# Kernel tuning notes

Measured on AMD Instinct MI355X. Metric: run time of the kernel, lower is better.

Reference implementation:

```python
import jax, jax.numpy as jnp
from jax import lax
import numpy as np

D_MODEL = 1024
BATCH = 8
SEQ = 4096
DEPTH = 1

MEM_LEN = 256
D_MIX = D_MODEL
DSA_HEADS = 8
DSA_HEAD_DIM = 64
IDX_HEADS = 8
IDX_DIM = 32
TOPK_MAX = 256
Q_BLOCK = 128
GLA_HEADS = 4
GLA_DK = 64
GLA_DV = 128
GLA_GATE_RANK = 16
GLA_GATE_TEMP = 16.0
GLA_CHUNK = 64
ROPE_THETA = 500000.0
ROPE_FRACTION = 4
XATTN_HEADS = 4
XATTN_HEAD_DIM = D_MODEL // XATTN_HEADS
PEER_N_KEYS = 128
PEER_N_EXPERTS = PEER_N_KEYS * PEER_N_KEYS
PEER_HEADS = 8
PEER_D_KEY = 256
PEER_TOPK = 16
PEER_BLOCK = 128
LN_EPS = 1e-5
RMS_EPS = 1e-6
DEEPNORM_ALPHA = (2.0 * DEPTH) ** 0.25
DEEPNORM_BETA = (8.0 * DEPTH) ** -0.25
IN_SPLITS = (
    DSA_HEADS * DSA_HEAD_DIM,
    DSA_HEADS * DSA_HEAD_DIM,
    DSA_HEADS * DSA_HEAD_DIM,
    IDX_HEADS * IDX_DIM,
    IDX_DIM,
    IDX_HEADS,
    GLA_HEADS * GLA_DK,
    GLA_HEADS * GLA_DK,
    GLA_HEADS * GLA_DV,
    GLA_GATE_RANK,
    GLA_HEADS * GLA_DV,
)
IN_IS_VALUE = (False, False, True, False, False, False, False, False, True, False, False)
IN_WIDTH = sum(IN_SPLITS)


def layer_norm(x, g, b):
    xf = x.astype(jnp.float32)
    mu = jnp.mean(xf, axis=-1, keepdims=True)
    var = jnp.mean(jnp.square(xf - mu), axis=-1, keepdims=True)
    return ((xf - mu) * lax.rsqrt(var + LN_EPS) * g.astype(jnp.float32) + b.astype(jnp.float32)).astype(x.dtype)


def rms_norm(x, g):
    xf = x.astype(jnp.float32)
    return xf * lax.rsqrt(jnp.mean(jnp.square(xf), axis=-1, keepdims=True) + RMS_EPS) * g.astype(jnp.float32)


def rotary_partial(x, positions):
    d = x.shape[-1]
    r = d // ROPE_FRACTION
    half = r // 2
    inv_freq = ROPE_THETA ** (-jnp.arange(half, dtype=jnp.float32) / half)
    ang = positions.astype(jnp.float32)[..., None] * inv_freq
    cos = jnp.cos(ang)[:, :, None, :]
    sin = jnp.sin(ang)[:, :, None, :]
    xf = x.astype(jnp.float32)
    x1, x2, x_pass = xf[..., :half], xf[..., half:r], xf[..., r:]
    out = jnp.concatenate([x1 * cos - x2 * sin, x2 * cos + x1 * sin, x_pass], axis=-1)
    return out.astype(x.dtype)


def dsa_attention(q, k, v, q_idx, k_idx, w_idx):
    B, S = q.shape[0], q.shape[1]
    n_sel = min(TOPK_MAX, S // 4)
    nb = S // Q_BLOCK

    def to_blocks(a):
        return jnp.moveaxis(a.reshape((B, nb, Q_BLOCK) + a.shape[2:]), 1, 0)

    k_idx_f = k_idx.astype(jnp.float32)
    key_pos = jnp.arange(S)
    b_ix = jnp.arange(B)[:, None, None]
    idx_scale = IDX_DIM ** -0.5
    w_scale = IDX_HEADS ** -0.5
    attn_scale = DSA_HEAD_DIM ** -0.5

    def block(args):
        blk, qb, qib, wb = args
        q_pos = blk * Q_BLOCK + jnp.arange(Q_BLOCK)
        causal = key_pos[None, :] <= q_pos[:, None]
        dots = jnp.einsum('bqhd,bsd->bqhs', qib.astype(jnp.float32), k_idx_f) * idx_scale
        score = jnp.einsum('bqh,bqhs->bqs', wb.astype(jnp.float32) * w_scale, jax.nn.relu(dots))
        score = jnp.where(causal[None], score, -jnp.inf)
        _, sel = lax.top_k(score, n_sel)
        valid = sel <= q_pos[None, :, None]
        k_sel = k[b_ix, sel]
        v_sel = v[b_ix, sel]
        logits = jnp.einsum('bqhd,bqkhd->bqhk', qb.astype(jnp.float32), k_sel.astype(jnp.float32)) * attn_scale
        logits = jnp.where(valid[:, :, None, :], logits, -jnp.inf)
        p = jax.nn.softmax(logits, axis=-1)
        return jnp.einsum('bqhk,bqkhd->bqhd', p.astype(v.dtype), v_sel)

    outs = lax.map(block, (jnp.arange(nb), to_blocks(q), to_blocks(q_idx), to_blocks(w_idx)))
    return jnp.moveaxis(outs, 0, 1).reshape(B, S, DSA_HEADS * DSA_HEAD_DIM)


def gla_chunked(q, k, v, log_a):
    B, S, H, dk = q.shape
    dv = v.shape[-1]
    C = GLA_CHUNK
    N = S // C

    def chunks(a):
        return a.astype(jnp.float32).reshape(B, N, C, H, a.shape[-1]).transpose(0, 3, 1, 2, 4)

    qc = chunks(q) * dk ** -0.5
    kc, vc, ac = chunks(k), chunks(v), chunks(log_a)
    bcum = jnp.cumsum(ac, axis=3)
    b_last = bcum[:, :, :, -1:, :]
    q_dec = qc * jnp.exp(bcum)
    k_inv = kc * jnp.exp(-bcum)
    k_to_end = kc * jnp.exp(b_last - bcum)
    causal = jnp.tril(jnp.ones((C, C), dtype=bool))
    attn = jnp.where(causal, jnp.einsum('bhncd,bhnsd->bhncs', q_dec, k_inv), 0.0)
    o_intra = jnp.einsum('bhncs,bhnse->bhnce', attn, vc)
    chunk_kv = jnp.einsum('bhnsd,bhnse->bhnde', k_to_end, vc)
    chunk_decay = jnp.exp(b_last[:, :, :, 0, :])

    def step(state, inp):
        decay, kv = inp
        return decay[..., None] * state + kv, state

    init = jnp.zeros((B, H, dk, dv), jnp.float32)
    _, prev = lax.scan(step, init, (jnp.moveaxis(chunk_decay, 2, 0), jnp.moveaxis(chunk_kv, 2, 0)))
    prev = jnp.moveaxis(prev, 0, 2)
    o_inter = jnp.einsum('bhncd,bhnde->bhnce', q_dec, prev)
    return (o_intra + o_inter).transpose(0, 2, 3, 1, 4).reshape(B, S, H, dv)


def hybrid_mixer(x, positions, w_in, gate_up, gate_bias, norm_g, w_out):
    B, S, _ = x.shape
    proj = jnp.einsum('bsd,de->bse', x, w_in)
    splits = np.cumsum(IN_SPLITS)[:-1].tolist()
    (q, k, v, q_idx, k_idx, w_idx, g_q, g_k, g_v, g_lr, g_r) = jnp.split(proj, splits, axis=-1)

    def heads(a, n):
        return a.reshape(B, S, n, a.shape[-1] // n)

    q = rotary_partial(heads(q, DSA_HEADS), positions)
    k = rotary_partial(heads(k, DSA_HEADS), positions)
    q_idx = rotary_partial(heads(q_idx, IDX_HEADS), positions)
    k_idx = rotary_partial(k_idx[:, :, None, :], positions)[:, :, 0, :]
    y_dsa = dsa_attention(q, k, heads(v, DSA_HEADS), q_idx, k_idx, w_idx)

    log_a = jax.nn.log_sigmoid((g_lr @ gate_up + gate_bias).astype(jnp.float32)) / GLA_GATE_TEMP
    o = gla_chunked(heads(g_q, GLA_HEADS), heads(g_k, GLA_HEADS), heads(g_v, GLA_HEADS),
                    log_a.reshape(B, S, GLA_HEADS, GLA_DK))
    o = rms_norm(o, norm_g).reshape(B, S, GLA_HEADS * GLA_DV).astype(x.dtype)
    y_gla = o * jax.nn.silu(g_r)

    y = jnp.concatenate([y_dsa, y_gla], axis=-1)
    return y @ w_out


def memory_cross_attention(x, mem, w_q, w_k, w_v, w_o):
    B, S, _ = x.shape
    M = mem.shape[1]
    q = (x @ w_q).reshape(B, S, XATTN_HEADS, XATTN_HEAD_DIM)
    k = (mem @ w_k).reshape(B, M, XATTN_HEADS, XATTN_HEAD_DIM)
    v = (mem @ w_v).reshape(B, M, XATTN_HEADS, XATTN_HEAD_DIM)
    logits = jnp.einsum('bshd,bmhd->bhsm', q.astype(jnp.float32), k.astype(jnp.float32)) * XATTN_HEAD_DIM ** -0.5
    p = jax.nn.softmax(logits, axis=-1).astype(v.dtype)
    o = jnp.einsum('bhsm,bmhd->bshd', p, v).reshape(B, S, D_MODEL)
    return o @ w_o


def peer(x, w_query, sub_keys_1, sub_keys_2, expert_down, expert_up):
    B, S, D = x.shape
    half = PEER_D_KEY // 2
    q = (x @ w_query).reshape(B, S, PEER_HEADS, PEER_D_KEY).astype(jnp.float32)
    s1 = jnp.einsum('bshd,nd->bshn', q[..., :half], sub_keys_1.astype(jnp.float32))
    s2 = jnp.einsum('bshd,nd->bshn', q[..., half:], sub_keys_2.astype(jnp.float32))
    v1, i1 = lax.top_k(s1, PEER_TOPK)
    v2, i2 = lax.top_k(s2, PEER_TOPK)
    n_cand = PEER_TOPK * PEER_TOPK
    cand = (v1[..., :, None] + v2[..., None, :]).reshape(B, S, PEER_HEADS, n_cand)
    cand_idx = (i1[..., :, None] * PEER_N_KEYS + i2[..., None, :]).reshape(B, S, PEER_HEADS, n_cand)
    top_s, pos = lax.top_k(cand, PEER_TOPK)
    experts = jnp.take_along_axis(cand_idx, pos, axis=-1)
    gates = jax.nn.softmax(top_s, axis=-1)

    T = B * S
    nb = T // PEER_BLOCK
    hk = PEER_HEADS * PEER_TOPK
    xb = x.reshape(nb, PEER_BLOCK, D)
    eb = experts.reshape(nb, PEER_BLOCK, hk)
    gb = gates.reshape(nb, PEER_BLOCK, hk)

    def block(args):
        xt, et, gt = args
        u = expert_down[et]
        act = jax.nn.gelu(jnp.einsum('td,tkd->tk', xt, u).astype(jnp.float32), approximate=False)
        vv = expert_up[et]
        return jnp.einsum('tk,tkd->td', (gt * act).astype(xt.dtype), vv)

    y = lax.map(block, (xb, eb, gb))
    return y.reshape(B, S, D)


def setup_inputs(seed: int = 0) -> dict:
    key = jax.random.key(seed)
    ks = jax.random.split(key, 24)
    f32 = jnp.float32
    nrm = lambda k, shape, scale: jax.random.normal(k, shape, f32) * scale
    col_scale = jnp.concatenate([jnp.full((n,), DEEPNORM_BETA if is_v else 1.0, f32)
                                 for n, is_v in zip(IN_SPLITS, IN_IS_VALUE)])
    return {
        "x": nrm(ks[0], (BATCH, SEQ, D_MODEL), 1.0),
        "positions": jnp.broadcast_to(jnp.arange(SEQ, dtype=jnp.int32)[None, :], (BATCH, SEQ)),
        "mem": nrm(ks[1], (BATCH, MEM_LEN, D_MODEL), 1.0),
        "w_in": nrm(ks[2], (DEPTH, D_MODEL, IN_WIDTH), D_MODEL ** -0.5) * col_scale,
        "gla_gate_up": nrm(ks[3], (DEPTH, GLA_GATE_RANK, GLA_HEADS * GLA_DK), GLA_GATE_RANK ** -0.5),
        "gla_gate_bias": nrm(ks[4], (DEPTH, GLA_HEADS * GLA_DK), 0.1),
        "gla_norm_g": 1.0 + nrm(ks[5], (DEPTH, GLA_DV), 0.01),
        "w_out": nrm(ks[6], (DEPTH, D_MIX, D_MODEL), D_MIX ** -0.5) * DEEPNORM_BETA,
        "ln_mix_g": 1.0 + nrm(ks[7], (DEPTH, D_MODEL), 0.01),
        "ln_mix_b": nrm(ks[8], (DEPTH, D_MODEL), 0.01),
        "xattn_w_q": nrm(ks[9], (DEPTH, D_MODEL, D_MODEL), D_MODEL ** -0.5),
        "xattn_w_k": nrm(ks[10], (DEPTH, D_MODEL, D_MODEL), D_MODEL ** -0.5),
        "xattn_w_v": nrm(ks[11], (DEPTH, D_MODEL, D_MODEL), D_MODEL ** -0.5) * DEEPNORM_BETA,
        "xattn_w_o": nrm(ks[12], (DEPTH, D_MODEL, D_MODEL), D_MODEL ** -0.5) * DEEPNORM_BETA,
        "ln_mem_g": 1.0 + nrm(ks[13], (DEPTH, D_MODEL), 0.01),
        "ln_mem_b": nrm(ks[14], (DEPTH, D_MODEL), 0.01),
        "peer_w_query": nrm(ks[15], (DEPTH, D_MODEL, PEER_HEADS * PEER_D_KEY), D_MODEL ** -0.5),
        "peer_sub_keys_1": nrm(ks[16], (DEPTH, PEER_N_KEYS, PEER_D_KEY // 2), (PEER_D_KEY // 2) ** -0.5),
        "peer_sub_keys_2": nrm(ks[17], (DEPTH, PEER_N_KEYS, PEER_D_KEY // 2), (PEER_D_KEY // 2) ** -0.5),
        "peer_expert_down": nrm(ks[18], (DEPTH, PEER_N_EXPERTS, D_MODEL), D_MODEL ** -0.5),
        "peer_expert_up": nrm(ks[19], (DEPTH, PEER_N_EXPERTS, D_MODEL), PEER_HEADS ** -0.5) * DEEPNORM_BETA,
        "ln_ffn_g": 1.0 + nrm(ks[20], (DEPTH, D_MODEL), 0.01),
        "ln_ffn_b": nrm(ks[21], (DEPTH, D_MODEL), 0.01),
    }


def reference(x, positions, mem, w_in, gla_gate_up, gla_gate_bias, gla_norm_g, w_out,
              ln_mix_g, ln_mix_b, xattn_w_q, xattn_w_k, xattn_w_v, xattn_w_o, ln_mem_g, ln_mem_b,
              peer_w_query, peer_sub_keys_1, peer_sub_keys_2, peer_expert_down, peer_expert_up,
              ln_ffn_g, ln_ffn_b):
# ... rest of the reference not shown
```

## Files before the change

### kernel.hip

```cpp
#include <hip/hip_runtime.h>
#include <hip/hip_cooperative_groups.h>
#include <cstdio>
#include <cmath>
namespace cg = cooperative_groups;

#define DI __device__ __forceinline__
typedef short bf16x8 __attribute__((ext_vector_type(8)));
typedef short bf16x4 __attribute__((ext_vector_type(4)));
typedef float f32x16 __attribute__((ext_vector_type(16)));
typedef float f32x4 __attribute__((ext_vector_type(4)));
typedef unsigned u32x4 __attribute__((ext_vector_type(4)));
typedef unsigned u32x2 __attribute__((ext_vector_type(2)));
typedef unsigned short u16;
typedef __bf16 bf2_t __attribute__((ext_vector_type(2)));
typedef float f2_t __attribute__((ext_vector_type(2)));

#define MFMA(a, b, c) __builtin_amdgcn_mfma_f32_32x32x16_bf16((a), (b), (c), 0, 0, 0)

constexpr int T_ = 32768;
constexpr int S_ = 4096;
constexpr int TMW = 2368;
constexpr int TM_Q = 0, TM_K = 512, TM_QI = 1024, TM_KI = 1280, TM_WI = 1312, TM_GLR = 1320, TM_GQ = 1344, TM_GK = 1600, TM_GR = 1856;
constexpr int PROJ_N = 3456;
constexpr float ALPHA = 1.189207115002721f;
// ... 1013 lines not shown
#pragma unroll
    for (int kt = 0; kt < 8; ++kt) Sx[kt] = zero16();
    const u16* qrow = qx + (((size_t)(b * 128 + qt) * 4 + h) * 16) * 512 + lane * 8;
    const u16* krow = mk + (((size_t)(b * 4 + h) * 8) * 16) * 512 + lane * 8;
#pragma unroll 2
    for (int ks = 0; ks < 16; ++ks) {
      bf16x8 qf = ldg8(qrow + ks * 512);
#pragma unroll
      for (int kt = 0; kt < 8; ++kt) Sx[kt] = MFMA(ldg8(krow + (kt * 16 + ks) * 512), qf, Sx[kt]);
    }
    float mx = -INFINITY;
#pragma unroll
    for (int kt = 0; kt < 8; ++kt)
#pragma unroll
      for (int i = 0; i < 16; ++i) mx = fmaxf(mx, Sx[kt][i]);
    mx = fmaxf(mx, __shfl_xor(mx, 32));
    float ls = 0.f;
    bf16x8 Pf[8][2];
#pragma unroll
    for (int kt = 0; kt < 8; ++kt) {
      float pv[16];
#pragma unroll
      for (int i = 0; i < 16; ++i) { pv[i] = __expf((Sx[kt][i] - mx) * 0.0625f); ls += pv[i]; }
#pragma unroll
      for (int s = 0; s < 2; ++s) Pf[kt][s] = pack8(pv[8 * s], pv[8 * s + 1], pv[8 * s + 2], pv[8 * s + 3], pv[8 * s + 4], pv[8 * s + 5], pv[8 * s + 6], pv[8 * s + 7]);
    }
    ls += __shfl_xor(ls, 32);
    const float inv = 1.f / ls;
#pragma unroll 1
    for (int dt = 0; dt < 8; ++dt) {
      f32x16 o = zero16();
      const u16* vrow = mv + ((((size_t)(b * 4 + h) * 8 + dt) * 8) * 2) * 512 + lane * 8;
#pragma unroll
      for (int kt = 0; kt < 8; ++kt)
#pragma unroll
        for (int s = 0; s < 2; ++s) o = MFMA(ldg8(vrow + (kt * 2 + s) * 512), Pf[kt][s], o);
#pragma unroll
      for (int g = 0; g < 4; ++g)
        st4bf(ox + (size_t)tok * 1024 + h * 256 + dt * 32 + 8 * g + 4 * lh, o[4 * g] * inv, o[4 * g + 1] * inv, o[4 * g + 2] * inv, o[4 * g + 3] * inv);
    }
  }
}

DI void peer_topk_item(const Params& p, int tt128, int head, char* smem) {
  float* sc = (float*)smem;
  float* topv = (float*)(smem + 132096);
  unsigned char* topi = (unsigned char*)(smem + 132096 + 16384);
  const u16* pq = (const u16*)(p.ws + OFF_QX);
  const u16* sk = (const u16*)(p.ws + OFF_SK);
  const int tid = threadIdx.x, lane = tid & 63, wave = tid >> 6, lr = lane & 31, lh = lane >> 5;
  const int tok0 = tt128 * 128;
  {
    const int half = wave >> 2, kt = wave & 3;
    bf16x8 af[8];
#pragma unroll
    for (int ks = 0; ks < 8; ++ks) af[ks] = ldg8(sk + (size_t)half * 16384 + (kt * 32 + lr) * 128 + ks * 16 + lh * 8);
#pragma unroll 1
    for (int tt = 0; tt < 4; ++tt) {
      f32x16 acc = zero16();
      const u16* brow = pq + (((((size_t)(tok0 >> 5) + tt) * 8 + head) * 2 + half) * 8) * 512 + lane * 8;
#pragma unroll
      for (int ks = 0; ks < 8; ++ks) acc = MFMA(af[ks], ldg8(brow + ks * 512), acc);
#pragma unroll
      for (int i = 0; i < 16; ++i) sc[(half * 128 + tt * 32 + lr) * 129 + kt * 32 + crow(i, lh)] = acc[i];
    }
  }
  __syncthreads();
  if (tid < 256) {
    float* row = sc + tid * 129;
    float gm[8]; int gi[8];
#pragma unroll
    for (int g = 0; g < 8; ++g) {
      float m = -INFINITY; int mi = g * 16;
#pragma unroll
      for (int j = 0; j < 16; ++j) { float v = row[g * 16 + j]; if (v > m) { m = v; mi = g * 16 + j; } }
      gm[g] = m; gi[g] = mi;
    }
#pragma unroll 1
    for (int r = 0; r < 16; ++r) {
      float best = gm[0]; int bg = 0; int bi = gi[0];
#pragma unroll
      for (int g = 1; g < 8; ++g) if (gm[g] > best) { best = gm[g]; bg = g; bi = gi[g]; }
      topv[tid * 16 + r] = best; topi[tid * 16 + r] = (unsigned char)bi;
      row[bi] = -INFINITY;
      float m = -INFINITY; int mi = bg * 16;
#pragma unroll
      for (int j = 0; j < 16; ++j) { float v = row[bg * 16 + j]; if (v > m) { m = v; mi = bg * 16 + j; } }
#pragma unroll
      for (int g = 0; g < 8; ++g) { gm[g] = (g == bg) ? m : gm[g]; gi[g] = (g == bg) ? mi : gi[g]; }
    }
  }
  __syncthreads();
  if (tid < 128) {
    const float* av = topv + tid * 16;
    const float* bv = topv + (128 + tid) * 16;
    const unsigned char* ai = topi + tid * 16;
    const unsigned char* bi_ = topi + (128 + tid) * 16;
    float cur[16]; int pp[16];
    const float b0 = bv[0];
#pragma unroll
    for (int i = 0; i < 16; ++i) { cur[i] = av[i] + b0; pp[i] = 0; }
    float sel[16]; int eid[16];
#pragma unroll
    for (int r = 0; r < 16; ++r) {
      float best = cur[0]; int bi = 0; int bj = pp[0];
#pragma unroll
      for (int i = 1; i < 16; ++i) if (cur[i] > best) { best = cur[i]; bi = i; bj = pp[i]; }
      sel[r] = best;
      eid[r] = (int)ai[bi] * 128 + (int)bi_[bj];
      const int nj = bj + 1;
      const float nv = (nj < 16) ? (av[bi] + bv[nj & 15]) : -INFINITY;
#pragma unroll
      for (int i = 0; i < 16; ++i) { cur[i] = (i == bi) ? nv : cur[i]; pp[i] = (i == bi) ? nj : pp[i]; }
    }
    float sum = 0.f;
    const float smax = sel[0];
#pragma unroll
    for (int r = 0; r < 16; ++r) { sel[r] = __expf(sel[r] - smax); sum += sel[r]; }
    const float inv = 1.f / sum;
    int* eo = (int*)(p.ws + OFF_EIDX) + (size_t)(tok0 + tid) * 128 + head * 16;
    float* go = (float*)(p.ws + OFF_GATE) + (size_t)(tok0 + tid) * 128 + head * 16;
#pragma unroll
    for (int r = 0; r < 16; ++r) { eo[r] = eid[r]; go[r] = sel[r] * inv; }
  }
  __syncthreads();
}

DI float dot2bf(unsigned a, unsigned b, float c) {
  return __builtin_amdgcn_fdot2_f32_bf16(__builtin_bit_cast(bf2_t, a), __builtin_bit_cast(bf2_t, b), c, false);
}

DI float reduce8(float (&part)[8], int lane) {
  float r4[4], r2[2], r1;
#pragma unroll
  for (int k = 0; k < 4; ++k) {
    float send = (lane & 1) ? part[2 * k] : part[2 * k + 1];
    float keep = (lane & 1) ? part[2 * k + 1] : part[2 * k];
    r4[k] = keep + __shfl_xor(send, 1);
  }
#pragma unroll
  for (int k = 0; k < 2; ++k) {
    float send = (lane & 2) ? r4[2 * k] : r4[2 * k + 1];
    float keep = (lane & 2) ? r4[2 * k + 1] : r4[2 * k];
    r2[k] = keep + __shfl_xor(send, 2);
  }
  {
    float send = (lane & 4) ? r2[0] : r2[1];
    float keep = (lane & 4) ? r2[1] : r2[0];
    r1 = keep + __shfl_xor(send, 4);
  }
  r1 += __shfl_xor(r1, 8);
  r1 += __shfl_xor(r1, 16);
  r1 += __shfl_xor(r1, 32);
  return r1;
}

DI void phase_peer_down(const Params& p) {
  const char* exd = p.ws + OFF_EXD;
  const float* esc = (const float*)(p.ws + OFF_ESC);
  const u16* hb = (const u16*)(p.ws + OFF_HB);
  const int* eidx = (const int*)(p.ws + OFF_EIDX);
  const float* gate = (const float*)(p.ws + OFF_GATE);
  float* coefw = (float*)(p.ws + OFF_COEF);
  const int lane = threadIdx.x & 63;
  const int gw = (blockIdx.x * blockDim.x + threadIdx.x) >> 6;
  const int nw = (gridDim.x * blockDim.x) >> 6;
#pragma unroll 1
  for (int tok = gw; tok < T_; tok += nw) {
    float x[16];
    {
      const u16* xr = hb + (size_t)tok * 1024 + lane * 16;
      u32x4 a = *reinterpret_cast<const u32x4*>(xr);
      u32x4 c = *reinterpret_cast<const u32x4*>(xr + 8);
#pragma unroll
      for (int w = 0; w < 4; ++w) { x[2 * w] = bflo(a[w]); x[2 * w + 1] = bfhi(a[w]); x[8 + 2 * w] = bflo(c[w]); x[8 + 2 * w + 1] = bfhi(c[w]); }
    }
#pragma unroll 1
    for (int half = 0; half < 2; ++half) {
      const size_t slot = (size_t)tok * 128 + half * 64 + lane;
      const int ev = eidx[slot];
      const float gv = gate[slot];
      float racc = 0.f, gacc = 0.f;
#pragma unroll 1
      for (int bi = 0; bi < 8; ++bi) {
        u32x4 dr[8];
#pragma unroll
        for (int k = 0; k < 8; ++k) {
          const int er = __builtin_amdgcn_readlane(ev, bi * 8 + k);
          dr[k] = *reinterpret_cast<const u32x4*>(exd + (size_t)er * 1024 + lane * 16);
        }
        const int pmine = bi * 8 + (lane & 7);
        const int emine = __shfl(ev, pmine);
        const float gsel = __shfl(gv, pmine);
        const float sd = esc[emine];
        const float su = esc[16384 + emine];
        float part[8];
#pragma unroll
        for (int k = 0; k < 8; ++k) {
          float a0 = 0.f, a1 = 0.f;
#pragma unroll
          for (int w = 0; w < 4; ++w) {
            f2_t lo = __builtin_amdgcn_cvt_pk_f32_fp8((int)dr[k][w], false);
            f2_t hi = __builtin_amdgcn_cvt_pk_f32_fp8((int)dr[k][w], true);
            a0 = fmaf(lo[0], x[4 * w], a0); a1 = fmaf(lo[1], x[4 * w + 1], a1);
            a0 = fmaf(hi[0], x[4 * w + 2], a0); a1 = fmaf(hi[1], x[4 * w + 3], a1);
          }
          part[k] = a0 + a1;
        }
        const float r1 = reduce8(part, lane) * sd;
        const bool mine = (lane >> 3) == bi;
        racc = mine ? r1 : racc; gacc = mine ? gsel * su : gacc;
      }
      const float act = 0.5f * racc * (1.f + erff(racc * 0.70710678118654752f));
      coefw[slot] = gacc * act;
    }
  }
}

DI void phase_peer_ffn(const Params& p) {
  const char* exu = p.ws + OFF_EXU;
  const float* h = (const float*)(p.ws + OFF_H);
  const int* eidx = (const int*)(p.ws + OFF_EIDX);
  const float* coefw = (const float*)(p.ws + OFF_COEF);
  const int lane = threadIdx.x & 63;
  const int gw = (blockIdx.x * blockDim.x + threadIdx.x) >> 6;
  const int nw = (gridDim.x * blockDim.x) >> 6;
  for (int tok = gw; tok < T_; tok += nw) {
    float yacc[16];
#pragma unroll
    for (int i = 0; i < 16; ++i) yacc[i] = 0.f;
    const int e_lo = eidx[(size_t)tok * 128 + lane];
    const int e_hi = eidx[(size_t)tok * 128 + 64 + lane];
    const float c_lo = coefw[(size_t)tok * 128 + lane];
    const float c_hi = coefw[(size_t)tok * 128 + 64 + lane];
#pragma unroll 1
    for (int eb = 0; eb < 8; ++eb) {
      const int ev = (eb < 4) ? e_lo : e_hi;
      const float cv = (eb < 4) ? c_lo : c_hi;
      const int lbase = (eb & 3) * 16;
      u32x4 ur[16];
#pragma unroll
      for (int k = 0; k < 16; ++k) {
        const int er = __builtin_amdgcn_readlane(ev, lbase + k);
        ur[k] = *reinterpret_cast<const u32x4*>(exu + (size_t)er * 1024 + lane * 16);
      }
#pragma unroll
      for (int k = 0; k < 16; ++k) {
        const float ck = __int_as_float(__builtin_amdgcn_readlane(__float_as_int(cv), lbase + k));
#pragma unroll
        for (int w = 0; w < 4; ++w) {
          f2_t lo = __builtin_amdgcn_cvt_pk_f32_fp8((int)ur[k][w], false);
          f2_t hi = __builtin_amdgcn_cvt_pk_f32_fp8((int)ur[k][w], true);
          yacc[4 * w] = fmaf(ck, lo[0], yacc[4 * w]);
          yacc[4 * w + 1] = fmaf(ck, lo[1], yacc[4 * w + 1]);
          yacc[4 * w + 2] = fmaf(ck, hi[0], yacc[4 * w + 2]);
          yacc[4 * w + 3] = fmaf(ck, hi[1], yacc[4 * w + 3]);
        }
      }
    }
    const float* xr = h + (size_t)tok * 1024 + lane * 16;
    float v[16];
#pragma unroll
    for (int c = 0; c < 4; ++c) {
      f32x4 t = *reinterpret_cast<const f32x4*>(xr + c * 4);
#pragma unroll
      for (int k = 0; k < 4; ++k) v[4 * c + k] = ALPHA * t[k] + yacc[4 * c + k];
    }
    float s = 0.f;
#pragma unroll
    for (int i = 0; i < 16; ++i) s += v[i];
    const float mean = wave_sum(s) * (1.f / 1024.f);
    float q = 0.f;
#pragma unroll
    for (int i = 0; i < 16; ++i) { float d = v[i] - mean; q += d * d; }
    const float rstd = rsqrtf(wave_sum(q) * (1.f / 1024.f) + 1e-5f);
    float* orow = p.out + (size_t)tok * 1024 + lane * 16;
#pragma unroll
    for (int c = 0; c < 4; ++c) {
      f32x4 gg = *reinterpret_cast<const f32x4*>(p.ln_ffn_g + lane * 16 + c * 4);
      f32x4 bb = *reinterpret_cast<const f32x4*>(p.ln_ffn_b + lane * 16 + c * 4);
      f32x4 o;
#pragma unroll
      for (int k = 0; k < 4; ++k) o[k] = (v[4 * c + k] - mean) * rstd * gg[k] + bb[k];
      *reinterpret_cast<f32x4*>(orow + c * 4) = o;
    }
  }
}

constexpr size_t OFF_BAR = 166 * MiB;
DI void gbar(unsigned* ctr, unsigned target) {
  asm volatile("s_waitcnt vmcnt(0)" ::: "memory");
  __syncthreads();
  if (threadIdx.x == 0) {
    __builtin_amdgcn_fence(__ATOMIC_RELEASE, "agent");
    asm volatile("s_waitcnt vmcnt(0)" ::: "memory");
    __hip_atomic_fetch_add(ctr, 1u, __ATOMIC_RELAXED, __HIP_MEMORY_SCOPE_AGENT);
    while (__hip_atomic_load(ctr, __ATOMIC_RELAXED, __HIP_MEMORY_SCOPE_AGENT) < target) __builtin_amdgcn_s_sleep(2);
    __builtin_amdgcn_fence(__ATOMIC_ACQUIRE, "agent");
    asm volatile("s_waitcnt vmcnt(0)" ::: "memory");
  }
  __syncthreads();
}

__global__ void __launch_bounds__(512) fwd_megakernel(Params p) {
  __shared__ __attribute__((aligned(1024))) char smem[155648];
  cg::grid_group grid = cg::this_grid();
  const int G = gridDim.x;
  char* ws = p.ws;
  unsigned* bar = (unsigned*)(ws + OFF_BAR);

  phase_prep(p, smem);
  grid.sync();

  phase_inproj(p, smem);
  gbar(bar, (unsigned)(1 * G));

  for (int k = 0; k * G < 1024; ++k) {
    int j = (k & 1) ? (G - 1 - (int)blockIdx.x) : (int)blockIdx.x;
    int idx = k * G + j;
    if (idx < 1024) dsa_thr_item(p, idx & 7, 127 - (idx >> 3), smem);
  }
  for (int it = blockIdx.x; it < 2048; it += G) gla_g1_item(p, it, smem);
  gbar(bar, (unsigned)(2 * G));

  for (int k = 0; k * G < 1024; ++k) {
    int j = (k & 1) ? (G - 1 - (int)blockIdx.x) : (int)blockIdx.x;
    int idx = k * G + j;
    if (idx < 1024) dsa_attn_item(p, idx & 7, 127 - (idx >> 3), smem);
  }
  gla_scan(p);
  gbar(bar, (unsigned)(3 * G));

  for (int it = blockIdx.x; it < 2048; it += G) gla_g3_item(p, it, smem);
  gbar(bar, (unsigned)(4 * G));

  phase_gemm<0>(p, (const u16*)(ws + OFF_XB), (const u16*)(ws + OFF_WOUT), 1024, p.x, (float*)(ws + OFF_H), nullptr, 0, smem);
  gbar(bar, (unsigned)(5 * G));
  phase_ln(p, (float*)(ws + OFF_H), (u16*)(ws + OFF_HB), p.ln_mix_g, p.ln_mix_b);
  gbar(bar, (unsigned)(6 * G));

  phase_gemm<2>(p, (const u16*)(ws + OFF_HB), (const u16*)(ws + OFF_WQ), 1024, nullptr, nullptr, (u16*)(ws + OFF_QX), 1024, smem);
  gbar(bar, (unsigned)(7 * G));
  phase_xattn(p);
  gbar(bar, (unsigned)(8 * G));
  phase_gemm<0>(p, (const u16*)(ws + OFF_OX), (const u16*)(ws + OFF_WO), 1024, (const float*)(ws + OFF_H), (float*)(ws + OFF_H), nullptr, 0, smem);
  gbar(bar, (unsigned)(9 * G));
  phase_ln(p, (float*)(ws + OFF_H), (u16*)(ws + OFF_HB), p.ln_mem_g, p.ln_mem_b);
  gbar(bar, (unsigned)(10 * G));

  phase_gemm<5>(p, (const u16*)(ws + OFF_HB), (const u16*)(ws + OFF_WPQ), 2048, nullptr, nullptr, (u16*)(ws + OFF_QX), 2048, smem);
  gbar(bar, (unsigned)(11 * G));
  for (int it = blockIdx.x; it < 2048; it += G) peer_topk_item(p, it >> 3, it & 7, smem);
  gbar(bar, (unsigned)(12 * G));
  phase_peer_down(p);
  gbar(bar, (unsigned)(13 * G));
  phase_peer_ffn(p);
}

extern "C" void kernel_launch(void* const* d_in, const int* in_sizes, int n_in,
                              void* d_out, int out_size, void* d_ws, size_t ws_size,
                              hipStream_t stream) {
  static int grid_blocks = 0;
  if (!grid_blocks) {
    int dev = 0, cus = 0, per_cu = 0;
    (void)hipGetDevice(&dev);
    (void)hipDeviceGetAttribute(&cus, hipDeviceAttributeMultiprocessorCount, dev);
    (void)hipOccupancyMaxActiveBlocksPerMultiprocessor(&per_cu, fwd_megakernel, 512, 0);
    if (per_cu > 1) per_cu = 1;
    grid_blocks = cus * per_cu;
    if (grid_blocks > 256) grid_blocks = 256;
    if (ws_size < 512 * MiB) fprintf(stderr, "workspace too small: %zu\n", ws_size);
  }
  Params p{};
  p.x = (const float*)d_in[0]; p.positions = (const int*)d_in[1]; p.mem = (const float*)d_in[2]; p.w_in = (const float*)d_in[3];
  p.gate_up = (const float*)d_in[4]; p.gate_bias = (const float*)d_in[5]; p.norm_g = (const float*)d_in[6]; p.w_out = (const float*)d_in[7];
  p.ln_mix_g = (const float*)d_in[8]; p.ln_mix_b = (const float*)d_in[9];
  p.wq = (const float*)d_in[10]; p.wk = (const float*)d_in[11]; p.wv = (const float*)d_in[12]; p.wo = (const float*)d_in[13];
  p.ln_mem_g = (const float*)d_in[14]; p.ln_mem_b = (const float*)d_in[15];
  p.w_pq = (const float*)d_in[16]; p.sk1 = (const float*)d_in[17]; p.sk2 = (const float*)d_in[18];
  p.ex_down = (const float*)d_in[19]; p.ex_up = (const float*)d_in[20];
  p.ln_ffn_g = (const float*)d_in[21]; p.ln_ffn_b = (const float*)d_in[22];
  p.out = (float*)d_out; p.ws = (char*)d_ws;
  (void)hipMemsetAsync((char*)d_ws + OFF_BAR, 0, 256, stream);
  void* args[] = {&p};
  hipError_t e = hipLaunchCooperativeKernel((void*)fwd_megakernel, dim3(grid_blocks), dim3(512), args, 0, stream);
  if (e != hipSuccess) fprintf(stderr, "cooperative launch failed: %s (grid %d)\n", hipGetErrorString(e), grid_blocks);
}
```

Baseline: 3.347 ms.

## Replace flat grid barrier with hierarchical per-XCD two-level barrier

The single global atomic counter barrier between megakernel phases is replaced by a two-level barrier. Blocks first arrive on a counter for their XCD, read from the hardware XCC id register. The last arriver on each XCD then joins a top-level counter, and XCD-local generation words release the waiting blocks. The aim is to cut cross-die atomic contention on one cache line, at the cost of more complex code, a spin timeout escape, and a larger barrier area to reset.

```diff
diff --git a/kernel.hip b/kernel.hip
--- a/kernel.hip
+++ b/kernel.hip
@@ -1339,18 +1339,83 @@
   __syncthreads();
 }
 
+#define XB_TMO      128
+#define XB_XCNT(j)  (256  + 64 * (j))
+#define XB_XSUB(j)  (1280 + 64 * (j))
+#define XB_XGEN(j)  (2304 + 64 * (j))
+#define XB_TOP      3328
+#define XB_TOPGEN   3392
+#define XCD_BAR_WORDS 3456
+#define XB_SPIN_CAP (1u << 18)
+#define LAS __attribute__((address_space(3)))
+DI unsigned xb_ld(unsigned* p)              { return __hip_atomic_load(p, __ATOMIC_RELAXED, __HIP_MEMORY_SCOPE_AGENT); }
+DI unsigned xb_add(unsigned* p, unsigned v) { return __hip_atomic_fetch_add(p, v, __ATOMIC_RELAXED, __HIP_MEMORY_SCOPE_AGENT); }
+DI unsigned xb_xcc_id() { return (unsigned)__builtin_amdgcn_s_getreg((3 << 11) | 20) & 0xFu; }
+#define XB_SPIN(cond, bar) do { unsigned _sp = 0; while (cond) { __builtin_amdgcn_s_sleep(1); \
+    if ((++_sp & 255u) == 0u) { if (xb_ld(&(bar)[XB_TMO])) break; if (_sp > XB_SPIN_CAP) { atomicAdd(&(bar)[XB_TMO], 1u); break; } } } } while (0)
+struct XcdBarrier { unsigned* bar; unsigned x; volatile LAS unsigned* st; };
+DI XcdBarrier xcd_barrier_post(unsigned* bar, volatile LAS unsigned* st) {
+  XcdBarrier b; b.bar = bar; b.x = xb_xcc_id(); b.st = st;
+  if (threadIdx.x == 0) (void)xb_add(&bar[XB_XCNT(b.x)], 1u);
+  return b;
+}
+DI void xcd_barrier_complete(unsigned* bar, unsigned x, unsigned& nloc, unsigned& nx) {
+  const unsigned G = gridDim.x;
+  unsigned sum, cnt, mine, sp = 0u;
+  for (;;) {
+    sum = 0u; cnt = 0u; mine = 0u;
+#pragma unroll
+    for (unsigned j = 0; j < 16; ++j) { const unsigned c = xb_ld(&bar[XB_XCNT(j)]); sum += c; cnt += (c > 0u) ? 1u : 0u; mine = (j == x) ? c : mine; }
+    if (sum == G) break;
+    __builtin_amdgcn_s_sleep(1);
+    if ((++sp & 255u) == 0u) { if (xb_ld(&bar[XB_TMO])) break; if (sp > XB_SPIN_CAP) { atomicAdd(&bar[XB_TMO], 1u); break; } }
+  }
+  nloc = mine > 0u ? mine : 1u; nx = cnt > 0u ? cnt : 1u;
+}
+DI void xcd_barrier(const XcdBarrier& b) {
+  asm volatile("s_waitcnt vmcnt(0)" ::: "memory");
+  __syncthreads();
+  if (threadIdx.x == 0) {
+    unsigned* bar = b.bar;
+    __builtin_amdgcn_s_waitcnt(0);
+    unsigned nloc = b.st[0], nx = b.st[1];
+    if (nloc == 0u) { xcd_barrier_complete(bar, b.x, nloc, nx); b.st[0] = nloc; b.st[1] = nx; }
+    const unsigned old = xb_add(&bar[XB_XSUB(b.x)], 1u);
+    const unsigned gen = old / nloc;
+    if (old + 1u == (gen + 1u) * nloc) {
+      __builtin_amdgcn_fence(__ATOMIC_RELEASE, "agent");
+      asm volatile("s_waitcnt vmcnt(0)" ::: "memory");
+      const unsigned og = xb_add(&bar[XB_TOP], 1u);
+      const unsigned tg = og / nx;
+      if (og + 1u == (tg + 1u) * nx) xb_add(&bar[XB_TOPGEN], 1u);
+      else XB_SPIN(xb_ld(&bar[XB_TOPGEN]) == tg, bar);
+      __builtin_amdgcn_fence(__ATOMIC_ACQUIRE, "agent");
+      xb_add(&bar[XB_XGEN(b.x)], 1u);
+      asm volatile("s_waitcnt vmcnt(0)" ::: "memory");
+    } else {
+      XB_SPIN(xb_ld(&bar[XB_XGEN(b.x)]) == gen, bar);
+      __builtin_amdgcn_fence(__ATOMIC_ACQUIRE, "agent");
+      asm volatile("s_waitcnt vmcnt(0)" ::: "memory");
+    }
+  }
+  __syncthreads();
+}
+
 __global__ void __launch_bounds__(512) fwd_megakernel(Params p) {
   __shared__ __attribute__((aligned(1024))) char smem[155648];
   cg::grid_group grid = cg::this_grid();
   const int G = gridDim.x;
   char* ws = p.ws;
   unsigned* bar = (unsigned*)(ws + OFF_BAR);
+  volatile LAS unsigned* xst = (volatile LAS unsigned*)(smem + 155648 - 16);
+  if (threadIdx.x == 0) { xst[0] = 0u; xst[1] = 0u; }
+  const XcdBarrier xb = xcd_barrier_post(bar, xst);
 
   phase_prep(p, smem);
   grid.sync();
 
   phase_inproj(p, smem);
-  gbar(bar, (unsigned)(1 * G));
+  xcd_barrier(xb);
 
   for (int k = 0; k * G < 1024; ++k) {
     int j = (k & 1) ? (G - 1 - (int)blockIdx.x) : (int)blockIdx.x;
@@ -1358,7 +1423,7 @@
     if (idx < 1024) dsa_thr_item(p, idx & 7, 127 - (idx >> 3), smem);
   }
   for (int it = blockIdx.x; it < 2048; it += G) gla_g1_item(p, it, smem);
-  gbar(bar, (unsigned)(2 * G));
+  xcd_barrier(xb);
 
   for (int k = 0; k * G < 1024; ++k) {
     int j = (k & 1) ? (G - 1 - (int)blockIdx.x) : (int)blockIdx.x;
@@ -1366,31 +1431,31 @@
     if (idx < 1024) dsa_attn_item(p, idx & 7, 127 - (idx >> 3), smem);
   }
   gla_scan(p);
-  gbar(bar, (unsigned)(3 * G));
+  xcd_barrier(xb);
 
   for (int it = blockIdx.x; it < 2048; it += G) gla_g3_item(p, it, smem);
-  gbar(bar, (unsigned)(4 * G));
+  xcd_barrier(xb);
 
   phase_gemm<0>(p, (const u16*)(ws + OFF_XB), (const u16*)(ws + OFF_WOUT), 1024, p.x, (float*)(ws + OFF_H), nullptr, 0, smem);
-  gbar(bar, (unsigned)(5 * G));
+  xcd_barrier(xb);
   phase_ln(p, (float*)(ws + OFF_H), (u16*)(ws + OFF_HB), p.ln_mix_g, p.ln_mix_b);
-  gbar(bar, (unsigned)(6 * G));
+  xcd_barrier(xb);
 
   phase_gemm<2>(p, (const u16*)(ws + OFF_HB), (const u16*)(ws + OFF_WQ), 1024, nullptr, nullptr, (u16*)(ws + OFF_QX), 1024, smem);
-  gbar(bar, (unsigned)(7 * G));
+  xcd_barrier(xb);
   phase_xattn(p);
-  gbar(bar, (unsigned)(8 * G));
+  xcd_barrier(xb);
   phase_gemm<0>(p, (const u16*)(ws + OFF_OX), (const u16*)(ws + OFF_WO), 1024, (const float*)(ws + OFF_H), (float*)(ws + OFF_H), nullptr, 0, smem);
-  gbar(bar, (unsigned)(9 * G));
+  xcd_barrier(xb);
   phase_ln(p, (float*)(ws + OFF_H), (u16*)(ws + OFF_HB), p.ln_mem_g, p.ln_mem_b);
-  gbar(bar, (unsigned)(10 * G));
+  xcd_barrier(xb);
 
   phase_gemm<5>(p, (const u16*)(ws + OFF_HB), (const u16*)(ws + OFF_WPQ), 2048, nullptr, nullptr, (u16*)(ws + OFF_QX), 2048, smem);
-  gbar(bar, (unsigned)(11 * G));
+  xcd_barrier(xb);
   for (int it = blockIdx.x; it < 2048; it += G) peer_topk_item(p, it >> 3, it & 7, smem);
-  gbar(bar, (unsigned)(12 * G));
+  xcd_barrier(xb);
   phase_peer_down(p);
-  gbar(bar, (unsigned)(13 * G));
+  xcd_barrier(xb);
   phase_peer_ffn(p);
 }
 
@@ -1418,7 +1483,7 @@
   p.ex_down = (const float*)d_in[19]; p.ex_up = (const float*)d_in[20];
   p.ln_ffn_g = (const float*)d_in[21]; p.ln_ffn_b = (const float*)d_in[22];
   p.out = (float*)d_out; p.ws = (char*)d_ws;
-  (void)hipMemsetAsync((char*)d_ws + OFF_BAR, 0, 256, stream);
+  (void)hipMemsetAsync((char*)d_ws + OFF_BAR, 0, XCD_BAR_WORDS * sizeof(unsigned), stream);
   void* args[] = {&p};
   hipError_t e = hipLaunchCooperativeKernel((void*)fwd_megakernel, dim3(grid_blocks), dim3(512), args, 0, stream);
   if (e != hipSuccess) fprintf(stderr, "cooperative launch failed: %s (grid %d)\n", hipGetErrorString(e), grid_blocks);
```

After: 3.159 ms. 5.6% less time.
